# Kernel tuning notes

Measured on AMD Instinct MI355X. Metric: run time of the kernel, lower is better.

The kernel has to match this reference:

```python
"""Hybrid decoder layer with two parallel causal token mixers on one RMS-normalised input.
Branch A: dilated sliding-window attention (LongNet-style mixture of dilations (128,1),(512,4),(2048,16)) with a shared T5 relative-position bias.
Branch B: chunkwise-parallel mLSTM matrix memory (xLSTM).
Both branches come from one combined input projection, each has a SiLU gate path, each is projected to D_MODEL,
merged by per-channel sigmoid gates, then one output projection, residual add, final RMSNorm.
Input x: (BATCH, SEQ, D_MODEL) float32. Output: (BATCH, SEQ, D_MODEL).
"""
import math
import jax
import jax.numpy as jnp
from jax import lax

D_MODEL = 1024
BATCH = 8
SEQ = 4096
DEPTH = 1

A_HEADS = 16
A_HEAD_DIM = 64
A_WIDTH = A_HEADS * A_HEAD_DIM
DILATED_PATTERNS = ((128, 1), (512, 4), (2048, 16))
N_BUCKETS = 32
MAX_EXACT = N_BUCKETS // 2
MAX_DISTANCE = 2048
M_HEADS = 4
M_WIDTH = 2 * D_MODEL
M_HEAD_DIM = M_WIDTH // M_HEADS
CONV_K = 4
QKV_BLOCK = 4
CHUNK = 64
EPS = 1e-6
N_IN = 4 * A_WIDTH + 3 * M_WIDTH + 2 * D_MODEL
SPLIT_POINTS = (A_WIDTH, 2 * A_WIDTH, 3 * A_WIDTH, 4 * A_WIDTH, 4 * A_WIDTH + M_WIDTH, 4 * A_WIDTH + 2 * M_WIDTH, 4 * A_WIDTH + 3 * M_WIDTH)


def rmsnorm(x, g):
    xf = x.astype(jnp.float32)
    y = xf * lax.rsqrt(jnp.mean(xf * xf, axis=-1, keepdims=True) + EPS)
    return (y * g.astype(jnp.float32)).astype(x.dtype)


def t5_bucket(dist):
    large = MAX_EXACT + (jnp.log(jnp.maximum(dist, MAX_EXACT).astype(jnp.float32) / MAX_EXACT)
                         / math.log(MAX_DISTANCE / MAX_EXACT) * (N_BUCKETS - MAX_EXACT)).astype(jnp.int32)
    return jnp.where(dist < MAX_EXACT, dist, jnp.minimum(large, N_BUCKETS - 1))


def dilated_band_attention(q, k, v, rel_bias, window, dilation):
    '''Query t attends to t, t-d, t-2d, ..., t-window. Keys are gathered by stride d
    (residue-major reshape), giving a band of window//d steps on each stride-d subsequence.
    Returns per-position output (B,S,H,dh), row max (B,S,H) and softmax denominator (B,S,H).'''
    B, S, H, dh = q.shape
    band = window // dilation
    span = band * dilation
    s_pad = -(-S // span) * span
    L = s_pad // dilation
    nb = L // band

    def to_blocks(t):
        t = jnp.pad(t, ((0, 0), (0, s_pad - S), (0, 0), (0, 0)))
        t = t.reshape(B, L, dilation, H, dh).transpose(0, 2, 3, 1, 4)
        return t.reshape(B, dilation, H, nb, band, dh)

    def with_prev(t):
        prev = jnp.pad(t, ((0, 0), (0, 0), (0, 0), (1, 0), (0, 0), (0, 0)))[:, :, :, :-1]
        return jnp.concatenate([prev, t], axis=4)

    qb = to_blocks(q)
    kc = with_prev(to_blocks(k))
    vc = with_prev(to_blocks(v))
    logits = jnp.einsum('brhnqc,brhnkc->brhnqk', qb, kc, preferred_element_type=jnp.float32) * (dh ** -0.5)
    qi = jnp.arange(band)[:, None]
    kj = jnp.arange(2 * band)[None, :]
    delta = qi + band - kj
    bias = rel_bias.astype(jnp.float32)[t5_bucket(jnp.clip(delta, 0, band) * dilation)]
    bias = jnp.transpose(bias, (2, 0, 1))[:, None]
    key_pos = jnp.arange(nb)[:, None, None] * band + kj[None] - band
    valid = (delta >= 0) & (delta <= band) & (key_pos >= 0)
    logits = jnp.where(valid, logits + bias, -jnp.inf)
    m = jnp.max(logits, axis=-1)
    p = jnp.exp(logits - m[..., None])
    s = jnp.sum(p, axis=-1)
    o = jnp.einsum('brhnqk,brhnkc->brhnqc', p, vc.astype(jnp.float32)) / s[..., None]

    def from_blocks(t):
        t = t.reshape((B, dilation, H, L) + t.shape[5:])
        t = jnp.moveaxis(t, 3, 1)
        return t.reshape((B, s_pad, H) + t.shape[4:])[:, :S]

    return from_blocks(o), from_blocks(m), from_blocks(s)


def dilated_attention(q, k, v, rel_bias):
    B, S, H, dh = q.shape
    outs = [dilated_band_attention(q, k, v, rel_bias, w, d) for (w, d) in DILATED_PATTERNS]
    o = jnp.stack([t[0] for t in outs])
    m = jnp.stack([t[1] for t in outs])
    s = jnp.stack([t[2] for t in outs])
    wgt = jnp.exp(m - jnp.max(m, axis=0, keepdims=True)) * s
    out = jnp.sum(wgt[..., None] * o, axis=0) / jnp.sum(wgt, axis=0)[..., None]
    return out.reshape(B, S, H * dh)


def causal_depthwise_conv(x, w, b):
    S = x.shape[1]
    xp = jnp.pad(x, ((0, 0), (CONV_K - 1, 0), (0, 0)))
    y = b
    for tap in range(CONV_K):
        y = y + xp[:, tap:tap + S] * w[tap]
    return y


def block_diag_proj(x, w):
    B, S, C = x.shape
    return jnp.einsum('bsgi,gio->bsgo', x.reshape(B, S, C // QKV_BLOCK, QKV_BLOCK), w).reshape(B, S, C)


def mlstm_chunkwise(q, k, v, li, lf):
    '''Stabilised mLSTM: C_t = f_t C_{t-1} + i_t v_t k_t^T, n_t = f_t n_{t-1} + i_t k_t,
    h_t = (C_t q_t) / max(|n_t . q_t|, 1), i_t = exp(li_t), f_t = exp(lf_t), running-max stabiliser m.
    q, k, v: (B,S,H,dh); li, lf: (B,S,H). Returns (B,S,H,dh) float32.'''
    B, S, H, dh = q.shape
    nc = S // CHUNK

    def chunks(t):
        t = t.astype(jnp.float32).reshape((B, nc, CHUNK, H) + t.shape[3:])
        return jnp.moveaxis(jnp.moveaxis(t, 1, 0), 3, 2)

    qc, kc, vc = chunks(q), chunks(k) * (dh ** -0.5), chunks(v)
    lic, lfc = chunks(li), chunks(lf)
    tril = jnp.tril(jnp.ones((CHUNK, CHUNK), dtype=bool))

    def step(carry, xs):
        C, n, m = carry
        qt, kt, vt, it, ft = xs
        b = jnp.cumsum(ft, axis=-1)
        g = b[..., -1]
        D = jnp.where(tril, b[..., :, None] - b[..., None, :] + it[..., None, :], -jnp.inf)
        inter = b + m[..., None]
        m_t = jnp.maximum(inter, jnp.max(D, axis=-1))
        qk = jnp.einsum('bhtd,bhsd->bhts', qt, kt) * jnp.exp(D - m_t[..., None])
        w_inter = jnp.exp(inter - m_t)
        num = w_inter[..., None] * jnp.einsum('bhtd,bhde->bhte', qt, C) + jnp.einsum('bhts,bhse->bhte', qk, vt)
        den = w_inter * jnp.einsum('bhtd,bhd->bht', qt, n) + jnp.sum(qk, axis=-1)
        h = num / jnp.maximum(jnp.abs(den), jnp.exp(-m_t))[..., None]
        to_end = g[..., None] - b + it
        m_new = jnp.maximum(g + m, jnp.max(to_end, axis=-1))
        w_s = jnp.exp(to_end - m_new[..., None])
        decay = jnp.exp(g + m - m_new)
        C_new = decay[..., None, None] * C + jnp.einsum('bhsd,bhse->bhde', kt * w_s[..., None], vt)
        n_new = decay[..., None] * n + jnp.einsum('bhs,bhsd->bhd', w_s, kt)
        return (C_new, n_new, m_new), h

    init = (jnp.zeros((B, H, dh, dh), jnp.float32), jnp.zeros((B, H, dh), jnp.float32), jnp.zeros((B, H), jnp.float32))
    _, h = lax.scan(step, init, (qc, kc, vc, lic, lfc))
    return jnp.transpose(h, (1, 0, 3, 2, 4)).reshape(B, S, H, dh)


def mlstm_branch(x_m, z_m, o_m, conv_w, conv_b, wq, wk, wv, w_if, b_if, head_norm_g, skip):
    B, S, _ = x_m.shape
    x_c = jax.nn.silu(causal_depthwise_conv(x_m, conv_w, conv_b))
    q = block_diag_proj(x_c, wq)
    k = block_diag_proj(x_c, wk)
    v = block_diag_proj(x_m, wv)
    gate_pre = (jnp.concatenate([q, k, v], axis=-1) @ w_if + b_if).astype(jnp.float32)
    li = gate_pre[..., :M_HEADS]
    lf = jax.nn.log_sigmoid(gate_pre[..., M_HEADS:])
    heads = lambda t: t.reshape(B, S, M_HEADS, M_HEAD_DIM)
    h = mlstm_chunkwise(heads(q), heads(k), heads(v), li, lf)
    h = jax.nn.sigmoid(heads(o_m).astype(jnp.float32)) * h
    mu = jnp.mean(h, axis=-1, keepdims=True)
    var = jnp.mean(jnp.square(h - mu), axis=-1, keepdims=True)
    h = (h - mu) * lax.rsqrt(var + EPS) * head_norm_g.astype(jnp.float32).reshape(M_HEADS, M_HEAD_DIM)
    h = h.reshape(B, S, M_WIDTH) + skip * x_c
    return h * jax.nn.silu(z_m)


def setup_inputs(seed: int = 0) -> dict:
    key = jax.random.key(seed)
    ks = jax.random.split(key, 20)
    nrm = lambda k, shape, scale: jax.random.normal(k, shape, jnp.float32) * scale
    n_blocks = M_WIDTH // QKV_BLOCK
    x = nrm(ks[0], (BATCH, SEQ, D_MODEL), 1.0)
    norm_in_g = 1.0 + nrm(ks[1], (DEPTH, D_MODEL), 0.02)
    w_in = nrm(ks[2], (DEPTH, D_MODEL, N_IN), D_MODEL ** -0.5)
    gate_b = nrm(ks[3], (DEPTH, 2 * D_MODEL), 0.01)
    conv_w = nrm(ks[4], (DEPTH, CONV_K, M_WIDTH), CONV_K ** -0.5)
    conv_b = nrm(ks[5], (DEPTH, M_WIDTH), 0.01)
    wq_m = nrm(ks[6], (DEPTH, n_blocks, QKV_BLOCK, QKV_BLOCK), QKV_BLOCK ** -0.5)
    wk_m = nrm(ks[7], (DEPTH, n_blocks, QKV_BLOCK, QKV_BLOCK), QKV_BLOCK ** -0.5)
    wv_m = nrm(ks[8], (DEPTH, n_blocks, QKV_BLOCK, QKV_BLOCK), QKV_BLOCK ** -0.5)
    w_if = nrm(ks[9], (DEPTH, 3 * M_WIDTH, 2 * M_HEADS), (3 * M_WIDTH) ** -0.5)
    b_if = jnp.concatenate([nrm(ks[10], (DEPTH, M_HEADS), 0.1),
                            jnp.linspace(3.0, 6.0, M_HEADS)[None] + nrm(ks[11], (DEPTH, M_HEADS), 0.01)], axis=-1)
    head_norm_g = 1.0 + nrm(ks[12], (DEPTH, M_WIDTH), 0.02)
    skip_m = 1.0 + nrm(ks[13], (DEPTH, M_WIDTH), 0.02)
    w_pa = nrm(ks[14], (DEPTH, A_WIDTH, D_MODEL), A_WIDTH ** -0.5)
    w_pb = nrm(ks[15], (DEPTH, M_WIDTH, D_MODEL), M_WIDTH ** -0.5)
    w_out = nrm(ks[16], (DEPTH, D_MODEL, D_MODEL), D_MODEL ** -0.5)
    rel_bias = nrm(ks[17], (N_BUCKETS, A_HEADS), 0.3)
    norm_out_g = 1.0 + nrm(ks[18], (D_MODEL,), 0.02)
    return {'x': x, 'norm_in_g': norm_in_g, 'w_in': w_in, 'gate_b': gate_b, 'conv_w': conv_w, 'conv_b': conv_b,
            'wq_m': wq_m, 'wk_m': wk_m, 'wv_m': wv_m, 'w_if': w_if, 'b_if': b_if, 'head_norm_g': head_norm_g,
            'skip_m': skip_m, 'w_pa': w_pa, 'w_pb': w_pb, 'w_out': w_out, 'rel_bias': rel_bias, 'norm_out_g': norm_out_g}


def reference(x, norm_in_g, w_in, gate_b, conv_w, conv_b, wq_m, wk_m, wv_m, w_if, b_if, head_norm_g,
              skip_m, w_pa, w_pb, w_out, rel_bias, norm_out_g):
    B, S, _ = x.shape
    h = x
    for layer in range(DEPTH):
        xn = rmsnorm(h, norm_in_g[layer])
        proj = xn @ w_in[layer]
        q_a, k_a, v_a, z_a, x_m, z_m, o_m, gates = jnp.split(proj, SPLIT_POINTS, axis=-1)
        to_heads = lambda t: t.reshape(B, S, A_HEADS, A_HEAD_DIM)
        y_a = dilated_attention(to_heads(q_a), to_heads(k_a), to_heads(v_a), rel_bias)
        y_a = (y_a * jax.nn.silu(z_a)) @ w_pa[layer]
        y_m = mlstm_branch(x_m, z_m, o_m, conv_w[layer], conv_b[layer], wq_m[layer], wk_m[layer], wv_m[layer],
                           w_if[layer], b_if[layer], head_norm_g[layer], skip_m[layer]) @ w_pb[layer]
        g = jax.nn.sigmoid(gates.astype(jnp.float32) + gate_b[layer])
        g_a, g_m = jnp.split(g, 2, axis=-1)
        merged = g_a * y_a + g_m * y_m
        h = h + (merged @ w_out[layer]).astype(h.dtype)
    return rmsnorm(h, norm_out_g)
```

## Files before the change

### kernel.hip

```cpp
#define MK_ONE_LAUNCH 1
#include <hip/hip_runtime.h>
#include <hip/hip_cooperative_groups.h>
#include <cstdio>
#include <cstdint>
namespace cg = cooperative_groups;
#define LAS __attribute__((address_space(3)))
#define GAS __attribute__((address_space(1)))
typedef unsigned short bf16;
typedef unsigned v4u __attribute__((ext_vector_type(4)));
typedef unsigned v2u __attribute__((ext_vector_type(2)));
typedef float f32x4 __attribute__((ext_vector_type(4)));
typedef float f32x16 __attribute__((ext_vector_type(16)));
typedef short bf16x8 __attribute__((ext_vector_type(8)));
typedef short s16x4 __attribute__((ext_vector_type(4)));
typedef float f32x2_t __attribute__((ext_vector_type(2)));
typedef __bf16 bf16x2_t __attribute__((ext_vector_type(2)));

constexpr int NWAVES = 8, NTHR = 512;
constexpr int BATCH = 8, SEQ = 4096, DM = 1024, MTOK = BATCH * SEQ;
constexpr int AH = 16, AHD = 64, AW = 1024;
constexpr int MH = 4, MHD = 512, MW = 2048;
constexpr int NIN = 12288;
constexpr int C_QA = 0, C_KA = 1024, C_VA = 2048, C_ZA = 3072, C_XM = 4096, C_ZM = 6144, C_OM = 8192, C_G = 10240;
constexpr int CHUNK = 64, NCHUNK = SEQ / CHUNK;
// ... 162 lines not shown
    bf16_t* g;
    DI void store8(int row, int col, f32x4 v0, f32x4 v1) const {
        ::v4u* p = (::v4u*)(g + (size_t)row * 2048 + col);
        f32x4 h0, h1; unpack_bf16x8(*p, h0, h1);
        *p = pack_bf16x8(h0 * v0, h1 * v1);
    }
    EPI_OPERATOR
};
struct EpiYM {
    const bf16_t* g; bf16_t* mrg;
    DI void store8(int row, int col, f32x4 v0, f32x4 v1) const {
        f32x4 t0, t1, g0, g1;
        unpack_bf16x8(*(const ::v4u*)(g + (size_t)row * 2048 + col), t0, t1);
        unpack_bf16x8(*(const ::v4u*)(g + (size_t)row * 2048 + 1024 + col), g0, g1);
        *(::v4u*)(mrg + (size_t)row * 1024 + col) = pack_bf16x8(t0 + g0 * v0, t1 + g1 * v1);
    }
    EPI_OPERATOR
};
struct EpiOut {
    const float* x; float* out;
    DI void store8(int row, int col, f32x4 v0, f32x4 v1) const {
        const size_t off = (size_t)row * 1024 + col;
        *(f32x4*)(out + off) = *(const f32x4*)(x + off) + v0;
        *(f32x4*)(out + off + 4) = *(const f32x4*)(x + off + 4) + v1;
    }
    EPI_OPERATOR
};
}
namespace pg8 {
template <class Epi, class Sched, bool ALIGN_EPI = false, bool SP2 = false>
__device__ __forceinline__ void gemm_phase(PG8_LAS unsigned char* lds, const Gemm g, const Sched& S, const Epi& E, const int tid_in) {
    const int tid = tid_in, wid = __builtin_amdgcn_readfirstlane(tid >> 6), lane = tid & 63, wr = wid >> 2, wc = wid & 3, fr = lane & 15, fq = lane >> 4;
    const int K = g.K, nt = K / BK;
    unsigned voffA[2], voffB[2];
#pragma unroll
    for (int i = 0; i < 2; ++i) { int R, C; stage_rc(tid * 16 + i * 8192, R, C); const int Rb = Epi::PERM ? ((R & ~31) + perm32(R & 31)) : R;
        voffA[i] = (unsigned)(R * K + C) * 2u; voffB[i] = (unsigned)(Rb * K + C) * 2u; }
    const size_t kstep = (size_t)(BK * 2);
    const size_t hstep = (size_t)HALF * K * 2;
    const size_t tstep = 2 * hstep;
    const unsigned ldsw = (unsigned)wid * 1024u;
    const int aoff = lds_byte(wr * 64 + fr, fq * 8), boff = lds_byte(wc * 32 + fr, fq * 8);
#define PG8_SA(b, h) (((b) * 2 + (h)) * HTB)
#define PG8_SB(b, h) ((4 + (b) * 2 + (h)) * HTB)
#define PG8_STAGE(bufoff, gbase, voff) do { _Pragma("unroll") for (int _i = 0; _i < 2; ++_i) \
        __builtin_amdgcn_global_load_lds((const unsigned*)((const char*)(gbase) + (voff)[_i]), (PG8_LAS unsigned*)(lds + (bufoff) + ldsw + _i * 8192), 16, 0, 0); } while (0)
#define PG8_LDA(dst, b, h) do { _Pragma("unroll") for (int m = 0; m < 4; ++m) _Pragma("unroll") for (int k = 0; k < 2; ++k) dst[m][k] = *(const PG8_LAS bf16x8*)(lds + PG8_SA(b, h) + aoff + m * 2048 + k * 1024); } while (0)
#define PG8_LDB(dst, b, h) do { _Pragma("unroll") for (int n = 0; n < 2; ++n) _Pragma("unroll") for (int k = 0; k < 2; ++k) dst[n][k] = *(const PG8_LAS bf16x8*)(lds + PG8_SB(b, h) + boff + n * 2048 + k * 1024); } while (0)
#define PG8_MMA(ai, bj, At, Bt) do { __builtin_amdgcn_s_setprio(1); _Pragma("unroll") for (int m = 0; m < 4; ++m) _Pragma("unroll") for (int n = 0; n < 2; ++n) _Pragma("unroll") for (int k = 0; k < 2; ++k) \
        acc[ai][bj][m][n] = __builtin_amdgcn_mfma_f32_16x16x32_bf16(Bt[n][k], At[m][k], acc[ai][bj][m][n], 0, 0, 0); __builtin_amdgcn_s_setprio(0); } while (0)
#define PG8_WAIT_V(n) asm volatile("s_waitcnt vmcnt(" #n ")" ::: "memory")
#define PG8_WAIT_L(n) asm volatile("s_waitcnt lgkmcnt(" #n ")" ::: "memory")
#define PG8_BAR __builtin_amdgcn_s_barrier()
#define PG8_SCHED __builtin_amdgcn_sched_barrier(0)
    Unit cur, nxt; int ui = 0;
    if (!S.next(0, cur)) return;
    f32x4 acc[2][2][4][2];
#pragma unroll
    for (int a = 0; a < 2; ++a)
#pragma unroll
        for (int b = 0; b < 2; ++b)
#pragma unroll
            for (int m = 0; m < 4; ++m)
#pragma unroll
                for (int n = 0; n < 2; ++n) acc[a][b][m][n] = (f32x4){0.f, 0.f, 0.f, 0.f};
    bf16x8 At[4][2], B0[2][2], B1[2][2];
    const char* cA = (const char*)g.A + (size_t)cur.pm * tstep; const char* cB = (const char*)g.Bt + (size_t)cur.pn * tstep;
    S.a_ready(cur);
    if constexpr (SP2) {
        PG8_STAGE(PG8_SB(0, 0), cB, voffB); PG8_STAGE(PG8_SB(0, 1), cB + hstep, voffB); PG8_STAGE(PG8_SA(0, 0), cA, voffA); PG8_STAGE(PG8_SA(0, 1), cA + hstep, voffA);
        if (wr == 1) PG8_BAR;
        PG8_WAIT_V(2); PG8_BAR;
        PG8_STAGE(PG8_SB(1, 0), cB + kstep, voffB); PG8_STAGE(PG8_SA(1, 0), cA + kstep, voffA); PG8_STAGE(PG8_SB(1, 1), cB + hstep + kstep, voffB);
        PG8_WAIT_V(6); PG8_BAR;
    } else {
        PG8_STAGE(PG8_SB(0, 0), cB, voffB); PG8_STAGE(PG8_SA(0, 0), cA, voffA); PG8_STAGE(PG8_SB(0, 1), cB + hstep, voffB); PG8_STAGE(PG8_SA(0, 1), cA + hstep, voffA);
        if (wr == 1) PG8_BAR;
        PG8_WAIT_V(4); PG8_BAR;
        PG8_STAGE(PG8_SB(1, 0), cB + kstep, voffB); PG8_STAGE(PG8_SA(1, 0), cA + kstep, voffA); PG8_STAGE(PG8_SB(1, 1), cB + hstep + kstep, voffB);
        PG8_WAIT_V(6); PG8_BAR;
    }
    for (;;) {
        const bool has_next = S.next(ui + 1, nxt);
        const char* nA = has_next ? (const char*)g.A + (size_t)nxt.pm * tstep : cA; const char* nB = has_next ? (const char*)g.Bt + (size_t)nxt.pn * tstep : cB;
        for (int t = 0; t < nt; t += 2) {
            const bool last = (t == nt - 2);
            const char* a1 = cA + (size_t)(t + 1) * kstep;
            const char* a2 = last ? nA : cA + (size_t)(t + 2) * kstep; const char* b2 = last ? nB : cB + (size_t)(t + 2) * kstep;
            const char* a3 = a2 + kstep; const char* b3 = b2 + kstep;
            if (last && has_next) S.a_ready(nxt);
            if constexpr (SP2) {
            PG8_LDB(B0, 0, 0); PG8_LDB(B1, 0, 1); PG8_SCHED; PG8_LDA(At, 0, 0); PG8_STAGE(PG8_SA(1, 1), a1 + hstep, voffA);
            PG8_WAIT_V(8); PG8_WAIT_L(0); PG8_BAR; PG8_MMA(0, 0, At, B0); PG8_MMA(0, 1, At, B1); PG8_BAR; PG8_SCHED;
            PG8_LDA(At, 0, 1); PG8_STAGE(PG8_SB(0, 0), b2, voffB); PG8_STAGE(PG8_SB(0, 1), b2 + hstep, voffB); PG8_STAGE(PG8_SA(0, 0), a2, voffA);
            PG8_WAIT_V(8); PG8_WAIT_L(0); PG8_BAR; PG8_MMA(1, 0, At, B0); PG8_MMA(1, 1, At, B1); PG8_BAR; PG8_SCHED;
            PG8_LDB(B0, 1, 0); PG8_LDB(B1, 1, 1); PG8_SCHED; PG8_LDA(At, 1, 0); PG8_STAGE(PG8_SA(0, 1), a2 + hstep, voffA);
            PG8_WAIT_V(8); PG8_WAIT_L(0); PG8_BAR; PG8_MMA(0, 0, At, B0); PG8_MMA(0, 1, At, B1); PG8_BAR; PG8_SCHED;
            PG8_LDA(At, 1, 1); PG8_STAGE(PG8_SB(1, 0), b3, voffB); PG8_STAGE(PG8_SB(1, 1), b3 + hstep, voffB); PG8_STAGE(PG8_SA(1, 0), a3, voffA);
            PG8_WAIT_V(8); PG8_WAIT_L(0); PG8_BAR; PG8_MMA(1, 0, At, B0); PG8_MMA(1, 1, At, B1); PG8_BAR; PG8_SCHED;
            } else {
            PG8_LDB(B0, 0, 0); PG8_SCHED; PG8_LDA(At, 0, 0); PG8_STAGE(PG8_SA(1, 1), a1 + hstep, voffA);
            PG8_WAIT_L(8); PG8_BAR; PG8_WAIT_L(0); PG8_MMA(0, 0, At, B0); PG8_BAR; PG8_SCHED;
            PG8_LDB(B1, 0, 1); PG8_STAGE(PG8_SB(0, 0), b2, voffB);
            PG8_BAR; PG8_WAIT_L(0); PG8_MMA(0, 1, At, B1); PG8_BAR;
            PG8_LDA(At, 0, 1); PG8_STAGE(PG8_SA(0, 0), a2, voffA);
            PG8_BAR; PG8_WAIT_L(0); PG8_MMA(1, 0, At, B0); PG8_BAR; PG8_SCHED;
            PG8_STAGE(PG8_SB(0, 1), b2 + hstep, voffB);
            PG8_WAIT_V(6); PG8_BAR; PG8_MMA(1, 1, At, B1); PG8_BAR;
            PG8_LDB(B0, 1, 0); PG8_SCHED; PG8_LDA(At, 1, 0); PG8_STAGE(PG8_SA(0, 1), a2 + hstep, voffA);
            PG8_WAIT_L(8); PG8_BAR; PG8_WAIT_L(0); PG8_MMA(0, 0, At, B0); PG8_BAR; PG8_SCHED;
            PG8_LDB(B1, 1, 1); PG8_STAGE(PG8_SB(1, 0), b3, voffB);
            PG8_BAR; PG8_WAIT_L(0); PG8_MMA(0, 1, At, B1); PG8_BAR;
            PG8_LDA(At, 1, 1); PG8_STAGE(PG8_SA(1, 0), a3, voffA);
            PG8_BAR; PG8_WAIT_L(0); PG8_MMA(1, 0, At, B0); PG8_BAR; PG8_SCHED;
            PG8_STAGE(PG8_SB(1, 1), b3 + hstep, voffB);
            PG8_WAIT_V(6); PG8_BAR; PG8_MMA(1, 1, At, B1); PG8_BAR;
            }
        }
        if constexpr (ALIGN_EPI) { if (wr == 0) PG8_BAR; }
        if constexpr (!Epi::AFTER_DRAIN) { E(acc, cur, wr, wc, fr, fq); S.done(cur); }
        if (!has_next) break;
#pragma unroll
        for (int a = 0; a < 2; ++a)
#pragma unroll
            for (int b = 0; b < 2; ++b)
#pragma unroll
                for (int m = 0; m < 4; ++m)
#pragma unroll
                    for (int n = 0; n < 2; ++n) acc[a][b][m][n] = (f32x4){0.f, 0.f, 0.f, 0.f};
        cur = nxt; cA = nA; cB = nB; ++ui;
        if constexpr (ALIGN_EPI) { if (wr == 1) PG8_BAR; }
    }
    PG8_WAIT_V(0);
    if constexpr (!ALIGN_EPI) { if (wr == 0) PG8_BAR; }
    PG8_BAR;
    if constexpr (Epi::AFTER_DRAIN) { E.fused(acc, cur, wr, wc, fr, fq, lds, wid, lane); S.done(cur); }
#undef PG8_SA
#undef PG8_SB
#undef PG8_STAGE
#undef PG8_LDA
#undef PG8_LDB
#undef PG8_MMA
#undef PG8_WAIT_V
#undef PG8_WAIT_L
#undef PG8_BAR
#undef PG8_SCHED
}
}
namespace att {
constexpr int KP = 144;
constexpr int K_OFF = 0, V_OFF = 384 * KP, B_OFF = 2 * 384 * KP, LDS_BYTES = B_OFF + 132 * 4;
struct Tensors { const bf16* Q; const bf16* K; const bf16* V; bf16* Oa; bf16* Ob; float* st; const float* biasL2; };

DI void unit(LAS unsigned char* lds, const Tensors& T, int u, int tid_in) {
    const int tid_ = wg_tid_local(tid_in);
    const int tid = tid_, lane = tid & 63, l31 = lane & 31, hi = lane >> 5, w = __builtin_amdgcn_readfirstlane(tid >> 6);
    const int bh = u / 48, rem = u % 48, p = rem >> 4, w16 = rem & 15;
    const int b = bh >> 4, h = bh & 15;
    const int dsh = 2 * p, nqb = 16 >> dsh, r = w16 / nqb, qblk = w16 % nqb;
    const size_t rowb = (size_t)b * SEQ;
    {
#pragma unroll
        for (int k = 0; k < 6; ++k) {
            const int id = tid + 512 * k, j = id >> 3, pc = id & 7;
            int pos = 256 * qblk - 128 + j; pos = pos < 0 ? 0 : pos;
            const size_t off = (rowb + r + ((size_t)pos << dsh)) * 1024 + h * 64 + pc * 8;
            const v4u kv = *(const v4u*)(T.K + off); const v4u vv = *(const v4u*)(T.V + off);
            *(LAS v4u*)(lds + K_OFF + j * KP + pc * 16) = kv;
            *(LAS v4u*)(lds + V_OFF + j * KP + pc * 16) = vv;
        }
        if (tid < 132) ((LAS float*)(lds + B_OFF))[tid] = T.biasL2[(p * 16 + h) * 132 + tid];
    }
    const int qpos = 256 * qblk + 32 * w + l31;
    const size_t qrow = rowb + r + ((size_t)qpos << dsh);
    bf16x8 qf[4];
#pragma unroll
    for (int d0 = 0; d0 < 4; ++d0) qf[d0] = *(const bf16x8*)(T.Q + qrow * 1024 + h * 64 + d0 * 16 + hi * 8);
    __syncthreads();
    f32x16 st[5];
#pragma unroll
    for (int kt = 0; kt < 5; ++kt) {
        f32x16 a = {};
#pragma unroll
        for (int d0 = 0; d0 < 4; ++d0) {
            const bf16x8 kf = *(const LAS bf16x8*)(lds + K_OFF + (32 * w + 32 * kt + l31) * KP + (16 * d0 + 8 * hi) * 2);
            a = MFMA32(kf, qf[d0], a);
        }
        st[kt] = a;
    }
    const LAS float* bl = (const LAS float*)(lds + B_OFF);
    float mx = -1e30f;
#pragma unroll
    for (int kt = 0; kt < 5; ++kt)
#pragma unroll
        for (int rr = 0; rr < 16; ++rr) {
            const int kl = crow(rr, hi);
            const int delta = 128 + l31 - 32 * kt - kl;
            const int pk = 256 * qblk - 128 + 32 * w + 32 * kt + kl;
            const bool valid = (delta >= 0) && (delta <= 128) && (pk >= 0);
            const int dc = delta < 0 ? 0 : (delta > 128 ? 128 : delta);
            const float s = valid ? st[kt][rr] + bl[dc] : -1e30f;
            st[kt][rr] = s; mx = fmaxf(mx, s);
        }
    mx = fmaxf(mx, __shfl_xor(mx, 32));
    float lsum = 0.f;
#pragma unroll
    for (int kt = 0; kt < 5; ++kt)
#pragma unroll
        for (int rr = 0; rr < 16; ++rr) { const float e = __builtin_amdgcn_exp2f(st[kt][rr] - mx); st[kt][rr] = e; lsum += e; }
    lsum += __shfl_xor(lsum, 32);
    f32x16 o[2]; o[0] = (f32x16){}; o[1] = (f32x16){};
    const int i16 = lane & 15, q4 = i16 >> 2, p4 = i16 & 3, gidx = (lane >> 4) & 1;
#pragma unroll
    for (int kt = 0; kt < 5; ++kt)
#pragma unroll
        for (int s2 = 0; s2 < 2; ++s2) {
            const bf16x8 pb = pack8(st[kt][8 * s2 + 0], st[kt][8 * s2 + 1], st[kt][8 * s2 + 2], st[kt][8 * s2 + 3], st[kt][8 * s2 + 4], st[kt][8 * s2 + 5], st[kt][8 * s2 + 6], st[kt][8 * s2 + 7]);
            const int jrow = 32 * w + 32 * kt + 16 * s2 + 4 * hi + q4;
#pragma unroll
            for (int dt = 0; dt < 2; ++dt) {
                const LAS unsigned char* a0 = lds + V_OFF + jrow * KP + (32 * dt + 16 * gidx + 4 * p4) * 2;
                const bf16x8 va = cat8(tr_read(a0), tr_read(a0 + 8 * KP));
                o[dt] = MFMA32(va, pb, o[dt]);
            }
        }
    const float inv = 1.0f / lsum;
    bf16* orow = (p == 0 ? T.Oa : T.Ob + (size_t)(p - 1) * MTOK * AW) + qrow * 1024 + h * 64;
#pragma unroll
    for (int dt = 0; dt < 2; ++dt)
#pragma unroll
        for (int g4 = 0; g4 < 4; ++g4) {
            v2u wv; wv.x = pk2(o[dt][4 * g4] * inv, o[dt][4 * g4 + 1] * inv); wv.y = pk2(o[dt][4 * g4 + 2] * inv, o[dt][4 * g4 + 3] * inv);
            *(v2u*)(orow + 32 * dt + 8 * g4 + 4 * hi) = wv;
        }
    if (hi == 0) { f32x2_t sv = {mx, lsum}; *(f32x2_t*)(T.st + ((size_t)p * MTOK + qrow) * 32 + h * 2) = sv; }
    __syncthreads();
}
DI void phase(LAS unsigned char* lds, const Tensors& T, int G, int blk, int wv) {
    for (int u = blk; u < BATCH * AH * 48; u += G) unit(lds, T, u, wv);
}
}
namespace mpre {
constexpr int TP = 144;
constexpr int XC_OFF = 0, XM_OFF = 256 * TP, QT_OFF = 2 * 256 * TP, RED_OFF = 3 * 256 * TP, GRED_OFF = RED_OFF + 4 * 4096, LDS_BYTES = GRED_OFF + 4 * 64 * 8 * 4;
struct Tensors { const bf16* xm; const bf16* halo; bf16* kimg; bf16* vimg; bf16* qimg; float* gp; bf16* S; const float* convw; const float* convb; const bf16* WcT; const bf16* WmT; const float* G; };

DI void unit(LAS unsigned char* lds, const Tensors& T, int u, int tid_in) {
    const int tid_ = wg_tid_local(tid_in);
    const int tid = tid_, lane = tid & 63, l31 = lane & 31, hi = lane >> 5, w = __builtin_amdgcn_readfirstlane(tid >> 6);
    const int h = u & 3, c = (u >> 2) & 63, b = u >> 8;
    const int g6 = lane, tp = w;
    const size_t tok0 = (size_t)b * SEQ + 64 * c;
    const int ti = w & 1, si = (w >> 1) & 1, kh = w >> 2;
    f32x16 sacc = {};
    f32x16 gacc = {};
    const int kq = w >> 1;
    const int i16 = lane & 15, q4 = i16 >> 2, p4 = i16 & 3, gidx = (lane >> 4) & 1;
#pragma unroll 1
    for (int hh = 0; hh < 2; ++hh) {
        const int gg = 128 * h + 64 * hh + g6, ch = 4 * gg;
        v2u xr[11];
#pragma unroll
        for (int k = 0; k < 11; ++k) {
            const int tl = 8 * tp - 3 + k;
            if (tl >= 0) xr[k] = *(const v2u*)(T.xm + (tok0 + tl) * 2048 + ch);
            else if (c > 0) xr[k] = *(const v2u*)(T.halo + ((size_t)(b * 64 + c - 1) * 3 + (3 + tl)) * 2048 + ch);
            else xr[k] = (v2u){0u, 0u};
        }
        float xmv[11][4];
#pragma unroll
        for (int k = 0; k < 11; ++k) { xmv[k][0] = bflo(xr[k].x); xmv[k][1] = bfhi(xr[k].x); xmv[k][2] = bflo(xr[k].y); xmv[k][3] = bfhi(xr[k].y); }
        float cw[4][4], cb[4], Gm[4][4];
        {
            const f32x4 b4 = *(const f32x4*)(T.convb + ch); cb[0] = b4[0]; cb[1] = b4[1]; cb[2] = b4[2]; cb[3] = b4[3];
#pragma unroll
            for (int tap = 0; tap < 4; ++tap) { const f32x4 w4 = *(const f32x4*)(T.convw + tap * 2048 + ch); cw[tap][0] = w4[0]; cw[tap][1] = w4[1]; cw[tap][2] = w4[2]; cw[tap][3] = w4[3]; }
#pragma unroll
            for (int i = 0; i < 4; ++i) { const f32x4 g4 = *(const f32x4*)(T.G + gg * 16 + i * 4); Gm[i][0] = g4[0]; Gm[i][1] = g4[1]; Gm[i][2] = g4[2]; Gm[i][3] = g4[3]; }
        }
        __syncthreads();
        unsigned xcp[4][4], xmp[4][4], qtp[4][4];
        float prev_xc[4], prev_q[4];
#pragma unroll
        for (int tl = 0; tl < 8; ++tl) {
            float xc[4], qt[4];
#pragma unroll
            for (int i = 0; i < 4; ++i) {
                float a = cb[i];
#pragma unroll
                for (int tap = 0; tap < 4; ++tap) a += cw[tap][i] * xmv[tl + tap][i];
                xc[i] = siluf_(a);
            }
#pragma unroll
            for (int i2 = 0; i2 < 4; ++i2) qt[i2] = xc[0] * Gm[0][i2] + xc[1] * Gm[1][i2] + xc[2] * Gm[2][i2] + xc[3] * Gm[3][i2];
            if (tl & 1) {
#pragma unroll
                for (int i = 0; i < 4; ++i) { xcp[i][tl >> 1] = pk2(prev_xc[i], xc[i]); qtp[i][tl >> 1] = pk2(prev_q[i], qt[i]); xmp[i][tl >> 1] = pk2(xmv[tl + 2][i], xmv[tl + 3][i]); }
            } else {
#pragma unroll
                for (int i = 0; i < 4; ++i) { prev_xc[i] = xc[i]; prev_q[i] = qt[i]; }
            }
        }
#pragma unroll
        for (int i = 0; i < 4; ++i) {
            const int off = (4 * g6 + i) * TP + 16 * tp;
            *(LAS v4u*)(lds + XC_OFF + off) = (v4u){xcp[i][0], xcp[i][1], xcp[i][2], xcp[i][3]};
            *(LAS v4u*)(lds + XM_OFF + off) = (v4u){xmp[i][0], xmp[i][1], xmp[i][2], xmp[i][3]};
            *(LAS v4u*)(lds + QT_OFF + off) = (v4u){qtp[i][0], qtp[i][1], qtp[i][2], qtp[i][3]};
        }
        __syncthreads();
        {
            const size_t ibase = ((size_t)((b * 4 + h) * 64 + c) * 64 + 32 * hh) * 1024;
#pragma unroll
            for (int k = 0; k < 4; ++k) {
                const int id = tid + 512 * k, f = id >> 6, L = id & 63;
                const int row = 32 * (f >> 2) + (L & 31), colb = (16 * (f & 3) + 4 * (L >> 5)) * 2;
                const v2u k0 = *(const LAS v2u*)(lds + XC_OFF + row * TP + colb), k1 = *(const LAS v2u*)(lds + XC_OFF + row * TP + colb + 16);
                const v2u v0 = *(const LAS v2u*)(lds + XM_OFF + row * TP + colb), v1 = *(const LAS v2u*)(lds + XM_OFF + row * TP + colb + 16);
                *(v4u*)((char*)T.kimg + ibase + (size_t)id * 16) = (v4u){k0.x, k0.y, k1.x, k1.y};
                *(v4u*)((char*)T.vimg + ibase + (size_t)id * 16) = (v4u){v0.x, v0.y, v1.x, v1.y};
            }
#pragma unroll
            for (int k = 0; k < 4; ++k) {
                const int f = 4 * w + k, tt = f & 1, cb0 = 16 * (f >> 1) + 4 * hi + q4;
                const LAS unsigned char* pq = lds + QT_OFF + cb0 * TP + (32 * tt + 16 * gidx + 4 * p4) * 2;
                const s16x4 lo = tr_read(pq), hi4 = tr_read(pq + 8 * TP);
                *(bf16x8*)((char*)T.qimg + ibase + (size_t)f * 1024 + lane * 16) = cat8(lo, hi4);
            }
        }
#pragma unroll
        for (int ks = 0; ks < 8; ++ks) {
            const int crow0 = 128 * kh + 16 * ks + 8 * hi + q4;
            const LAS unsigned char* pa = lds + XC_OFF + crow0 * TP + (32 * si + 16 * gidx + 4 * p4) * 2;
            const LAS unsigned char* pb = lds + QT_OFF + crow0 * TP + (32 * ti + 16 * gidx + 4 * p4) * 2;
            const bf16x8 af = cat8(tr_read(pa), tr_read(pa + 4 * TP));
            const bf16x8 bfr = cat8(tr_read(pb), tr_read(pb + 4 * TP));
            sacc = MFMA32(af, bfr, sacc);
        }
#pragma unroll
        for (int ks = 0; ks < 4; ++ks) {
            const int crow1 = 64 * kq + 16 * ks + 8 * hi + q4;
            const LAS unsigned char* pc_ = lds + XC_OFF + crow1 * TP + (32 * ti + 16 * gidx + 4 * p4) * 2;
            const LAS unsigned char* pm_ = lds + XM_OFF + crow1 * TP + (32 * ti + 16 * gidx + 4 * p4) * 2;
            const bf16x8 ac = cat8(tr_read(pc_), tr_read(pc_ + 4 * TP));
            const bf16x8 am = cat8(tr_read(pm_), tr_read(pm_ + 4 * TP));
            const int c0 = 512 * h + 256 * hh + 64 * kq + 16 * ks + 8 * hi;
            const bf16x8 bc = *(const bf16x8*)(T.WcT + (l31 & 7) * 2048 + c0);
            const bf16x8 bm = *(const bf16x8*)(T.WmT + (l31 & 7) * 2048 + c0);
            gacc = MFMA32(ac, bc, gacc);
            gacc = MFMA32(am, bm, gacc);
        }
    }
    if (l31 < 8) {
#pragma unroll
        for (int r = 0; r < 16; ++r) ((LAS float*)(lds + GRED_OFF))[(kq * 64 + 32 * ti + crow(r, hi)) * 8 + l31] = gacc[r];
    }
    __syncthreads();
    if (kh == 1) {
#pragma unroll
        for (int g4 = 0; g4 < 4; ++g4) *(LAS f32x4*)(lds + RED_OFF + ((w & 3) * 4 + g4) * 1024 + lane * 16) = (f32x4){sacc[4 * g4], sacc[4 * g4 + 1], sacc[4 * g4 + 2], sacc[4 * g4 + 3]};
    }
    __syncthreads();
    { const LAS float* gr = (const LAS float*)(lds + GRED_OFF);
      T.gp[((size_t)h * 8 + (tid & 7)) * MTOK + tok0 + (tid >> 3)] = gr[tid] + gr[512 + tid] + gr[1024 + tid] + gr[1536 + tid]; }
    if (kh == 0) {
        float tot[16];
#pragma unroll
        for (int g4 = 0; g4 < 4; ++g4) {
            const f32x4 o = *(const LAS f32x4*)(lds + RED_OFF + ((w & 3) * 4 + g4) * 1024 + lane * 16);
            tot[4 * g4] = sacc[4 * g4] + o[0]; tot[4 * g4 + 1] = sacc[4 * g4 + 1] + o[1]; tot[4 * g4 + 2] = sacc[4 * g4 + 2] + o[2]; tot[4 * g4 + 3] = sacc[4 * g4 + 3] + o[3];
        }
        char* sp = (char*)T.S + (size_t)((b * 4 + h) * 64 + c) * 8192;
#pragma unroll
        for (int kk = 0; kk < 2; ++kk)
            *(bf16x8*)(sp + ((2 * si + kk) * 2 + ti) * 1024 + lane * 16) = pack8(tot[8 * kk], tot[8 * kk + 1], tot[8 * kk + 2], tot[8 * kk + 3], tot[8 * kk + 4], tot[8 * kk + 5], tot[8 * kk + 6], tot[8 * kk + 7]);
    }
    __syncthreads();
}
DI void phase(LAS unsigned char* lds, const Tensors& T, int G, int blk, int wv) {
    for (int u = blk; u < BATCH * NCHUNK * MH; u += G) unit(lds, T, u, wv);
}
}
namespace mscan {
constexpr int P_OFF = 0;
constexpr int V_OFF = 131072;
constexpr int DEN_OFF = V_OFF + 16384;
constexpr int NS_OFF = DEN_OFF + 4096;
constexpr int NSB_OFF = NS_OFF + 2048;
constexpr int TMP_OFF = NSB_OFF + 1024, SCW_OFF = TMP_OFF + 128, LDS_BYTES = SCW_OFF + 8 * 896;
static_assert(LDS_BYTES <= 163840 - 16, "scan LDS");
struct Tensors { const bf16* q; const bf16* k; const bf16* v; const bf16* S; const float* gp; const float* bif; float* scal; bf16* hm; };

// ... 609 lines not shown
```

Baseline: 2.342 ms.

## Prefetch next attention unit's K/V/Q into registers while computing current

The attention phase loop is restructured so the global loads of K, V, Q and bias for the next work unit are issued into registers right after the LDS barrier and overlap with the current unit's MFMA and softmax work. Bias values are batch-read from LDS before use, and the cross-lane reduction switches from shfl to bperm. This hides global load latency but raises register pressure (twelve v4u plus the Q fragments held across the compute), which may reduce occupancy.

```diff
diff --git a/kernel.hip b/kernel.hip
--- a/kernel.hip
+++ b/kernel.hip
@@ -338,92 +338,116 @@
 constexpr int K_OFF = 0, V_OFF = 384 * KP, B_OFF = 2 * 384 * KP, LDS_BYTES = B_OFF + 132 * 4;
 struct Tensors { const bf16* Q; const bf16* K; const bf16* V; bf16* Oa; bf16* Ob; float* st; const float* biasL2; };
 
-DI void unit(LAS unsigned char* lds, const Tensors& T, int u, int tid_in) {
-    const int tid_ = wg_tid_local(tid_in);
+struct UnitId { int b, h, p, dsh, r, qblk; };
+DI UnitId decode(int u) { UnitId d; const int bh = u / 48, rem = u % 48; d.p = rem >> 4; const int w16 = rem & 15; d.b = bh >> 4; d.h = bh & 15; d.dsh = 2 * d.p; const int nqb = 16 >> d.dsh; d.r = w16 / nqb; d.qblk = w16 % nqb; return d; }
+
+DI void phase(LAS unsigned char* lds, const Tensors& T, int G, int blk, int wv) {
+    const int tid_ = wg_tid_local(wv);
     const int tid = tid_, lane = tid & 63, l31 = lane & 31, hi = lane >> 5, w = __builtin_amdgcn_readfirstlane(tid >> 6);
-    const int bh = u / 48, rem = u % 48, p = rem >> 4, w16 = rem & 15;
-    const int b = bh >> 4, h = bh & 15;
-    const int dsh = 2 * p, nqb = 16 >> dsh, r = w16 / nqb, qblk = w16 % nqb;
-    const size_t rowb = (size_t)b * SEQ;
-    {
+    const int NU = BATCH * AH * 48;
+    const int i16 = lane & 15, q4 = i16 >> 2, p4 = i16 & 3, gidx = (lane >> 4) & 1;
+    v4u kreg[6], vreg[6]; bf16x8 qf[4]; float breg = 0.f;
+    auto fetch = [&](int u) {
+        const UnitId d = decode(u);
+        const size_t rowb = (size_t)d.b * SEQ;
 #pragma unroll
         for (int k = 0; k < 6; ++k) {
             const int id = tid + 512 * k, j = id >> 3, pc = id & 7;
-            int pos = 256 * qblk - 128 + j; pos = pos < 0 ? 0 : pos;
-            const size_t off = (rowb + r + ((size_t)pos << dsh)) * 1024 + h * 64 + pc * 8;
-            const v4u kv = *(const v4u*)(T.K + off); const v4u vv = *(const v4u*)(T.V + off);
-            *(LAS v4u*)(lds + K_OFF + j * KP + pc * 16) = kv;
-            *(LAS v4u*)(lds + V_OFF + j * KP + pc * 16) = vv;
-        }
-        if (tid < 132) ((LAS float*)(lds + B_OFF))[tid] = T.biasL2[(p * 16 + h) * 132 + tid];
-    }
-    const int qpos = 256 * qblk + 32 * w + l31;
-    const size_t qrow = rowb + r + ((size_t)qpos << dsh);
-    bf16x8 qf[4];
-#pragma unroll
-    for (int d0 = 0; d0 < 4; ++d0) qf[d0] = *(const bf16x8*)(T.Q + qrow * 1024 + h * 64 + d0 * 16 + hi * 8);
-    __syncthreads();
-    f32x16 st[5];
-#pragma unroll
-    for (int kt = 0; kt < 5; ++kt) {
-        f32x16 a = {};
-#pragma unroll
-        for (int d0 = 0; d0 < 4; ++d0) {
-            const bf16x8 kf = *(const LAS bf16x8*)(lds + K_OFF + (32 * w + 32 * kt + l31) * KP + (16 * d0 + 8 * hi) * 2);
-            a = MFMA32(kf, qf[d0], a);
-        }
-        st[kt] = a;
-    }
-    const LAS float* bl = (const LAS float*)(lds + B_OFF);
-    float mx = -1e30f;
-#pragma unroll
-    for (int kt = 0; kt < 5; ++kt)
-#pragma unroll
-        for (int rr = 0; rr < 16; ++rr) {
-            const int kl = crow(rr, hi);
-            const int delta = 128 + l31 - 32 * kt - kl;
-            const int pk = 256 * qblk - 128 + 32 * w + 32 * kt + kl;
-            const bool valid = (delta >= 0) && (delta <= 128) && (pk >= 0);
-            const int dc = delta < 0 ? 0 : (delta > 128 ? 128 : delta);
-            const float s = valid ? st[kt][rr] + bl[dc] : -1e30f;
-            st[kt][rr] = s; mx = fmaxf(mx, s);
-        }
-    mx = fmaxf(mx, __shfl_xor(mx, 32));
-    float lsum = 0.f;
-#pragma unroll
-    for (int kt = 0; kt < 5; ++kt)
-#pragma unroll
-        for (int rr = 0; rr < 16; ++rr) { const float e = __builtin_amdgcn_exp2f(st[kt][rr] - mx); st[kt][rr] = e; lsum += e; }
-    lsum += __shfl_xor(lsum, 32);
-    f32x16 o[2]; o[0] = (f32x16){}; o[1] = (f32x16){};
-    const int i16 = lane & 15, q4 = i16 >> 2, p4 = i16 & 3, gidx = (lane >> 4) & 1;
-#pragma unroll
-    for (int kt = 0; kt < 5; ++kt)
-#pragma unroll
-        for (int s2 = 0; s2 < 2; ++s2) {
-            const bf16x8 pb = pack8(st[kt][8 * s2 + 0], st[kt][8 * s2 + 1], st[kt][8 * s2 + 2], st[kt][8 * s2 + 3], st[kt][8 * s2 + 4], st[kt][8 * s2 + 5], st[kt][8 * s2 + 6], st[kt][8 * s2 + 7]);
-            const int jrow = 32 * w + 32 * kt + 16 * s2 + 4 * hi + q4;
-#pragma unroll
-            for (int dt = 0; dt < 2; ++dt) {
-                const LAS unsigned char* a0 = lds + V_OFF + jrow * KP + (32 * dt + 16 * gidx + 4 * p4) * 2;
-                const bf16x8 va = cat8(tr_read(a0), tr_read(a0 + 8 * KP));
-                o[dt] = MFMA32(va, pb, o[dt]);
-            }
-        }
-    const float inv = 1.0f / lsum;
-    bf16* orow = (p == 0 ? T.Oa : T.Ob + (size_t)(p - 1) * MTOK * AW) + qrow * 1024 + h * 64;
-#pragma unroll
-    for (int dt = 0; dt < 2; ++dt)
-#pragma unroll
-        for (int g4 = 0; g4 < 4; ++g4) {
-            v2u wv; wv.x = pk2(o[dt][4 * g4] * inv, o[dt][4 * g4 + 1] * inv); wv.y = pk2(o[dt][4 * g4 + 2] * inv, o[dt][4 * g4 + 3] * inv);
-            *(v2u*)(orow + 32 * dt + 8 * g4 + 4 * hi) = wv;
-        }
-    if (hi == 0) { f32x2_t sv = {mx, lsum}; *(f32x2_t*)(T.st + ((size_t)p * MTOK + qrow) * 32 + h * 2) = sv; }
-    __syncthreads();
-}
-DI void phase(LAS unsigned char* lds, const Tensors& T, int G, int blk, int wv) {
-    for (int u = blk; u < BATCH * AH * 48; u += G) unit(lds, T, u, wv);
+            int pos = 256 * d.qblk - 128 + j; pos = pos < 0 ? 0 : pos;
+            const size_t off = (rowb + d.r + ((size_t)pos << d.dsh)) * 1024 + d.h * 64 + pc * 8;
+            kreg[k] = *(const v4u*)(T.K + off); vreg[k] = *(const v4u*)(T.V + off);
+        }
+        const int qpos = 256 * d.qblk + 32 * w + l31;
+        const size_t qrow = rowb + d.r + ((size_t)qpos << d.dsh);
+#pragma unroll
+        for (int d0 = 0; d0 < 4; ++d0) qf[d0] = *(const bf16x8*)(T.Q + qrow * 1024 + d.h * 64 + d0 * 16 + hi * 8);
+        if (tid < 132) breg = T.biasL2[(d.p * 16 + d.h) * 132 + tid];
+    };
+    int u = blk;
+    if (u < NU) fetch(u);
+#pragma unroll 1
+    for (; u < NU; u += G) {
+        const UnitId d = decode(u);
+        const size_t rowb = (size_t)d.b * SEQ;
+        const int qpos = 256 * d.qblk + 32 * w + l31;
+        const size_t qrow = rowb + d.r + ((size_t)qpos << d.dsh);
+#pragma unroll
+        for (int k = 0; k < 6; ++k) {
+            const int id = tid + 512 * k, j = id >> 3, pc = id & 7;
+            *(LAS v4u*)(lds + K_OFF + j * KP + pc * 16) = kreg[k];
+            *(LAS v4u*)(lds + V_OFF + j * KP + pc * 16) = vreg[k];
+        }
+        if (tid < 132) ((LAS float*)(lds + B_OFF))[tid] = breg;
+        bf16x8 qc[4];
+#pragma unroll
+        for (int d0 = 0; d0 < 4; ++d0) qc[d0] = qf[d0];
+        __syncthreads();
+        fetch(u + G < NU ? u + G : u);
+        f32x16 st[5];
+#pragma unroll
+        for (int kt = 0; kt < 5; ++kt) {
+            f32x16 a = {};
+#pragma unroll
+            for (int d0 = 0; d0 < 4; ++d0) {
+                const bf16x8 kf = *(const LAS bf16x8*)(lds + K_OFF + (32 * w + 32 * kt + l31) * KP + (16 * d0 + 8 * hi) * 2);
+                a = MFMA32(kf, qc[d0], a);
+            }
+            st[kt] = a;
+        }
+        const LAS float* bl = (const LAS float*)(lds + B_OFF);
+        float mx = -1e30f;
+#pragma unroll
+        for (int kt = 0; kt < 5; ++kt) {
+            float bv[16];
+#pragma unroll
+            for (int rr = 0; rr < 16; ++rr) {
+                const int delta = 128 + l31 - 32 * kt - crow(rr, hi);
+                bv[rr] = bl[delta < 0 ? 0 : (delta > 128 ? 128 : delta)];
+            }
+            asm volatile("" : "+v"(bv[0]), "+v"(bv[1]), "+v"(bv[2]), "+v"(bv[3]), "+v"(bv[4]), "+v"(bv[5]), "+v"(bv[6]), "+v"(bv[7]), "+v"(bv[8]), "+v"(bv[9]), "+v"(bv[10]), "+v"(bv[11]), "+v"(bv[12]), "+v"(bv[13]), "+v"(bv[14]), "+v"(bv[15]));
+#pragma unroll
+            for (int rr = 0; rr < 16; ++rr) {
+                const int kl = crow(rr, hi);
+                const int delta = 128 + l31 - 32 * kt - kl;
+                const int pk = 256 * d.qblk - 128 + 32 * w + 32 * kt + kl;
+                const bool valid = (delta >= 0) && (delta <= 128) && (pk >= 0);
+                const float s_ = valid ? st[kt][rr] + bv[rr] : -1e30f;
+                st[kt][rr] = s_; mx = fmaxf(mx, s_);
+            }
+        }
+        mx = fmaxf(mx, bperm(mx, lane ^ 32));
+        float lsum = 0.f;
+#pragma unroll
+        for (int kt = 0; kt < 5; ++kt)
+#pragma unroll
+            for (int rr = 0; rr < 16; ++rr) { const float e = __builtin_amdgcn_exp2f(st[kt][rr] - mx); st[kt][rr] = e; lsum += e; }
+        lsum += bperm(lsum, lane ^ 32);
+        f32x16 o[2]; o[0] = (f32x16){}; o[1] = (f32x16){};
+#pragma unroll
+        for (int kt = 0; kt < 5; ++kt)
+#pragma unroll
+            for (int s2 = 0; s2 < 2; ++s2) {
+                const bf16x8 pb = pack8(st[kt][8 * s2 + 0], st[kt][8 * s2 + 1], st[kt][8 * s2 + 2], st[kt][8 * s2 + 3], st[kt][8 * s2 + 4], st[kt][8 * s2 + 5], st[kt][8 * s2 + 6], st[kt][8 * s2 + 7]);
+                const int jrow = 32 * w + 32 * kt + 16 * s2 + 4 * hi + q4;
+#pragma unroll
+                for (int dt = 0; dt < 2; ++dt) {
+                    const LAS unsigned char* a0 = lds + V_OFF + jrow * KP + (32 * dt + 16 * gidx + 4 * p4) * 2;
+                    const bf16x8 va = cat8(tr_read(a0), tr_read(a0 + 8 * KP));
+                    o[dt] = MFMA32(va, pb, o[dt]);
+                }
+            }
+        const float inv = 1.0f / lsum;
+        bf16* orow = (d.p == 0 ? T.Oa : T.Ob + (size_t)(d.p - 1) * MTOK * AW) + qrow * 1024 + d.h * 64;
+#pragma unroll
+        for (int dt = 0; dt < 2; ++dt)
+#pragma unroll
+            for (int g4 = 0; g4 < 4; ++g4) {
+                v2u wv_; wv_.x = pk2(o[dt][4 * g4] * inv, o[dt][4 * g4 + 1] * inv); wv_.y = pk2(o[dt][4 * g4 + 2] * inv, o[dt][4 * g4 + 3] * inv);
+                *(v2u*)(orow + 32 * dt + 8 * g4 + 4 * hi) = wv_;
+            }
+        if (hi == 0) { f32x2_t sv = {mx, lsum}; *(f32x2_t*)(T.st + ((size_t)d.p * MTOK + qrow) * 32 + d.h * 2) = sv; }
+        __syncthreads();
+    }
 }
 }
 namespace mpre {
```

Measured after the change: 2.292 ms. -2.1%, faster.
